# Kernel optimization log

Measured on AMD Instinct MI355X. Metric: run time of the kernel, lower is better.

The kernel has to match this reference:

```python
import jax, jax.numpy as jnp
from jax import lax

D_MODEL = 1024
BATCH = 4
SEQ = 8192
DEPTH = 2

GRID_W = 64
CTX_LEN = 256
N_MIXERS = 2
CHUNK = 128
D_FF = 2816
FFN_RES = 0.5
NORM_EPS = 1e-6
N_MOD = 9

M_HEADS = 8
M_DK = D_MODEL // 16
M_DV = D_MODEL // M_HEADS
M_QK = M_HEADS * M_DK
M_V = M_HEADS * M_DV
CONV_W = 5
M_IN = 2 * M_QK + 2 * M_V + 4 * M_HEADS
M_INIT = -1e30

R_HEADS = 4
R_DK = D_MODEL // R_HEADS
R_DV = 2 * R_DK
R_QK = R_HEADS * R_DK
R_V = R_HEADS * R_DV
R_IN = 2 * R_QK + 2 * R_V
ROPE_BASE = 10000.0

N_A = (DEPTH + 1) // 2
N_B = DEPTH // 2


F32 = jnp.float32


def rmsnorm(h, g):
    hf = h.astype(F32)
    y = hf * lax.rsqrt(jnp.mean(hf * hf, axis=-1, keepdims=True) + NORM_EPS)
    return (y * g.astype(F32)).astype(h.dtype)


def modnorm(h, g, mod, j):
    return rmsnorm(h, g) * (1 + mod[:, :, 3 * j + 1]) + mod[:, :, 3 * j]


def swiglu(h, w13, w2):
    a, b = jnp.split(h @ w13, 2, axis=-1)
    return (jax.nn.silu(a) * b) @ w2


def half_ffn(h, mod, g, w13, w2, j):
    return h + FFN_RES * mod[:, :, 3 * j + 2] * swiglu(modnorm(h, g, mod, j), w13, w2)


def to_heads(a, n_heads):
    B, T, _ = a.shape
    return a.reshape(B, T, n_heads, -1).transpose(0, 2, 1, 3)


def head_norm(o):
    mu = jnp.mean(o, axis=-1, keepdims=True)
    var = jnp.mean(jnp.square(o - mu), axis=-1, keepdims=True)
    o = (o - mu) * lax.rsqrt(var + NORM_EPS)
    B, H, T, d = o.shape
    return o.transpose(0, 2, 1, 3).reshape(B, T, H * d)


def to_chunks(a):
    B, H, T = a.shape[:3]
    a = a.reshape(B, H, T // CHUNK, CHUNK, *a.shape[3:])
    return jnp.moveaxis(a, 2, 0)


def from_chunks(a):
    a = jnp.moveaxis(a, 0, 2)
    return a.reshape(a.shape[0], a.shape[1], -1, *a.shape[4:])


def centred_dwconv(a, w):
    C = a.shape[-1]
    return lax.conv_general_dilated(
        a, w[:, None, :].astype(a.dtype), window_strides=(1,),
        padding=[(CONV_W // 2, CONV_W // 2)],
        dimension_numbers=("NWC", "WIO", "NWC"), feature_group_count=C)


def run_bidirectional(scan_fw, scan_bw, ctx_fw, ctx_bw, lat_fw, lat_bw, init):
    flip = lambda xs: tuple(jnp.flip(a, axis=2) for a in xs)
    oc_f, st_f = scan_fw(ctx_fw, init)
    ox_f, _ = scan_fw(lat_fw, st_f)
    oc_b, st_b = scan_bw(flip(ctx_bw), init)
    ox_b, _ = scan_bw(flip(lat_bw), st_b)
    return oc_f + jnp.flip(oc_b, axis=2), ox_f + jnp.flip(ox_b, axis=2)


def mlstm_scan(inputs, state):
    tri = jnp.tril(jnp.ones((CHUNK, CHUNK), dtype=bool))

    def step(carry, inp):
        C, n, m = carry
        q, k, v, ig, lf = inp
        b = jnp.cumsum(lf, axis=-1)
        a = b + m[..., None]
        d = jnp.where(tri, b[..., :, None] - b[..., None, :] + ig[..., None, :], -jnp.inf)
        m_t = jnp.maximum(a, jnp.max(d, axis=-1))
        w_inter = jnp.exp(a - m_t)
        s = jnp.einsum("bhtd,bhsd->bhts", q, k) * jnp.exp(d - m_t[..., None])
        num = w_inter[..., None] * jnp.einsum("bhtd,bhde->bhte", q, C) + jnp.einsum("bhts,bhse->bhte", s, v)
        den = w_inter * jnp.einsum("bhtd,bhd->bht", q, n) + jnp.sum(s, axis=-1)
        h = num / jnp.maximum(jnp.abs(den), jnp.exp(-m_t))[..., None]
        g_prev = b[..., -1] + m
        g_s = b[..., -1:] - b + ig
        m_new = jnp.maximum(g_prev, jnp.max(g_s, axis=-1))
        w_prev = jnp.exp(g_prev - m_new)
        w_s = jnp.exp(g_s - m_new[..., None])
        C = w_prev[..., None, None] * C + jnp.einsum("bhs,bhsd,bhse->bhde", w_s, k, v)
        n = w_prev[..., None] * n + jnp.einsum("bhs,bhsd->bhd", w_s, k)
        return (C, n, m_new), h

    state, h = lax.scan(step, state, tuple(to_chunks(a) for a in inputs))
    return from_chunks(h), state


def retention_scan(inputs, R, lg):
    pos = jnp.arange(CHUNK, dtype=F32)
    diff = pos[:, None] - pos[None, :]
    dec = jnp.exp(jnp.where(diff >= 0, diff[None] * lg[:, None, None], -jnp.inf))
    xi = jnp.exp((pos[None] + 1.0) * lg[:, None])
    zeta = jnp.exp((CHUNK - 1.0 - pos)[None] * lg[:, None])
    g_chunk = jnp.exp(CHUNK * lg)

    def step(R, inp):
        q, k, v = inp
        s = jnp.einsum("bhtd,bhsd->bhts", q, k) * dec
        o = jnp.einsum("bhts,bhse->bhte", s, v) + jnp.einsum("bhtd,bhde->bhte", q, R) * xi[..., None]
        R = g_chunk[:, None, None] * R + jnp.einsum("bhsd,bhse->bhde", k * zeta[..., None], v)
        return R, o

    R, o = lax.scan(step, R, tuple(to_chunks(a) for a in inputs))
    return from_chunks(o), R


def axial_rope(a, rows):
    n_pairs = a.shape[-1] // 2
    n_f = n_pairs // 2
    inv = jnp.power(ROPE_BASE, -jnp.arange(n_f, dtype=F32) / n_f)
    row = jnp.broadcast_to(jnp.arange(rows, dtype=F32)[:, None], (rows, GRID_W)).reshape(-1)
    col = jnp.broadcast_to(jnp.arange(GRID_W, dtype=F32)[None, :], (rows, GRID_W)).reshape(-1)
    ang = jnp.concatenate([row[:, None] * inv, col[:, None] * inv], axis=-1)
    cos, sin = jnp.cos(ang), jnp.sin(ang)
    ap = a.reshape(*a.shape[:-1], n_pairs, 2)
    ae, ao = ap[..., 0], ap[..., 1]
    return jnp.stack([ae * cos - ao * sin, ae * sin + ao * cos], axis=-1).reshape(a.shape)


def mlstm_mixer(hc, hx, w_in, gate_b, conv_w, norm_g, w_out, with_ctx_out):
    def project(h):
        B, T, _ = h.shape
        u = h @ w_in
        qk, v, o, gates = jnp.split(u, [2 * M_QK, 2 * M_QK + M_V, 2 * M_QK + 2 * M_V], axis=-1)
        qk = jax.nn.silu(centred_dwconv(qk, conv_w))
        q, k = jnp.split(qk, 2, axis=-1)
        q = to_heads(q, M_HEADS).astype(F32)
        k = to_heads(k, M_HEADS).astype(F32) * (M_DK ** -0.5)
        v = to_heads(v, M_HEADS).astype(F32)
        g = (gates + gate_b).astype(F32).reshape(B, T, 4, M_HEADS).transpose(2, 0, 3, 1)
        fw = (q, k, v, g[0], jax.nn.log_sigmoid(g[1]))
        bw = (q, k, v, g[2], jax.nn.log_sigmoid(g[3]))
        return fw, bw, o

    c_fw, c_bw, oc = project(hc)
    x_fw, x_bw, ox = project(hx)
    B = hx.shape[0]
    init = (jnp.zeros((B, M_HEADS, M_DK, M_DV), F32), jnp.zeros((B, M_HEADS, M_DK), F32),
            jnp.full((B, M_HEADS), M_INIT, F32))
    hc_sum, hx_sum = run_bidirectional(mlstm_scan, mlstm_scan, c_fw, c_bw, x_fw, x_bw, init)

    def out(hs, o, ref):
        y = head_norm(hs) * norm_g.astype(F32) * jax.nn.sigmoid(o.astype(F32))
        return y.astype(ref.dtype) @ w_out

    yx = out(hx_sum, ox, hx)
    yc = out(hc_sum, oc, hc) if with_ctx_out else None
    return yx, yc


def retention_mixer(hc, hx, rows, w_in, decay_logit, norm_g, w_out, with_ctx_out):
    def project(h, rope):
        u = h @ w_in
        q, k, v, g = jnp.split(u, [R_QK, 2 * R_QK, 2 * R_QK + R_V], axis=-1)
        q = to_heads(q, R_HEADS).astype(F32)
        k = to_heads(k, R_HEADS).astype(F32) * (R_DK ** -0.5)
        v = to_heads(v, R_HEADS).astype(F32)
        if rope:
            q, k = axial_rope(q, rows), axial_rope(k, rows)
        return (q, k, v), g

    lg = jax.nn.log_sigmoid(decay_logit.astype(F32))
    c_in, gc = project(hc, False)
    x_in, gx = project(hx, True)
    B = hx.shape[0]
    init = jnp.zeros((B, R_HEADS, R_DK, R_DV), F32)
    scan_fw = lambda inp, st: retention_scan(inp, st, lg[0])
    scan_bw = lambda inp, st: retention_scan(inp, st, lg[1])
    oc_sum, ox_sum = run_bidirectional(scan_fw, scan_bw, c_in, c_in, x_in, x_in, init)

    def out(o, g, ref):
        y = head_norm(o) * norm_g.astype(F32) * jax.nn.silu(g.astype(F32))
        return y.astype(ref.dtype) @ w_out

    yx = out(ox_sum, gx, hx)
    yc = out(oc_sum, gc, hc) if with_ctx_out else None
    return yx, yc


def setup_inputs(seed: int = 0) -> dict:
    key = jax.random.key(seed)
    ks = jax.random.split(key, 20)
    nrm = lambda k, shape, s: jax.random.normal(k, shape, F32) * s
    x = nrm(ks[0], (BATCH, SEQ, D_MODEL), 1.0)
    c = nrm(ks[1], (BATCH, D_MODEL), 1.0)
    ctx = nrm(ks[2], (BATCH, CTX_LEN, D_MODEL), 1.0)
    c_ctx = nrm(ks[3], (D_MODEL,), 1.0)
    mod_w = nrm(ks[4], (DEPTH, D_MODEL, N_MOD * D_MODEL), 0.5 * D_MODEL ** -0.5)
    mod_b = nrm(ks[5], (DEPTH, N_MOD * D_MODEL), 0.01)
    norm_g = 1.0 + nrm(ks[6], (DEPTH, 3, D_MODEL), 0.01)
    ffn_w13 = nrm(ks[7], (DEPTH, 2, D_MODEL, 2 * D_FF), D_MODEL ** -0.5)
    ffn_w2 = nrm(ks[8], (DEPTH, 2, D_FF, D_MODEL), D_FF ** -0.5)
    m_w_in = nrm(ks[9], (N_A, D_MODEL, M_IN), D_MODEL ** -0.5)
    f_bias = jnp.linspace(3.0, 6.0, M_HEADS, dtype=F32)
    zero_h = jnp.zeros((M_HEADS,), F32)
    m_gate_b = jnp.concatenate([zero_h, f_bias, zero_h, f_bias]) + nrm(ks[10], (N_A, 4 * M_HEADS), 0.1)
    m_conv_w = nrm(ks[11], (N_A, CONV_W, 2 * M_QK), CONV_W ** -0.5)
    m_norm_g = 1.0 + nrm(ks[12], (N_A, M_V), 0.01)
    m_w_out = nrm(ks[13], (N_A, M_V, D_MODEL), M_V ** -0.5)
    r_w_in = nrm(ks[14], (N_B, D_MODEL, R_IN), D_MODEL ** -0.5)
    decay0 = jnp.log(jnp.exp2(5.0 + jnp.arange(R_HEADS, dtype=F32)) - 1.0)
    r_decay = decay0 + nrm(ks[15], (N_B, 2, R_HEADS), 0.05)
    r_norm_g = 1.0 + nrm(ks[16], (N_B, R_V), 0.01)
    r_w_out = nrm(ks[17], (N_B, R_V, D_MODEL), R_V ** -0.5)
    final_g = 1.0 + nrm(ks[18], (D_MODEL,), 0.01)
    return {"x": x, "c": c, "ctx": ctx, "c_ctx": c_ctx, "mod_w": mod_w, "mod_b": mod_b,
            "norm_g": norm_g, "ffn_w13": ffn_w13, "ffn_w2": ffn_w2, "m_w_in": m_w_in,
            "m_gate_b": m_gate_b, "m_conv_w": m_conv_w, "m_norm_g": m_norm_g, "m_w_out": m_w_out,
            "r_w_in": r_w_in, "r_decay": r_decay, "r_norm_g": r_norm_g, "r_w_out": r_w_out,
# ... rest of the reference not shown
```

## Files before the change

### kernel.hip

```cpp
#include <hip/hip_runtime.h>
#include <hip/hip_cooperative_groups.h>
#include <cstdio>
#include <cstring>
namespace cg = cooperative_groups;

typedef unsigned short u16;
typedef short bf16x8 __attribute__((ext_vector_type(8)));
typedef short s16x4 __attribute__((ext_vector_type(4)));
typedef float f32x4 __attribute__((ext_vector_type(4)));
typedef unsigned u32x4 __attribute__((ext_vector_type(4)));
typedef unsigned u32x2 __attribute__((ext_vector_type(2)));
#define LAS __attribute__((address_space(3)))
typedef LAS unsigned char* ldsp;

#define NT 33792
#define NL 32768
#define LDS_BYTES 155648

enum { PH_INIT = 0, PH_NORM, PH_GEMM, PH_MCONV, PH_MA, PH_MB, PH_MC, PH_RA, PH_RB, PH_RC, PH_FINAL, PH_NOP };
enum { EPI_SWIGLU = 0, EPI_RESID, EPI_MLSTM_U, EPI_RET_U, EPI_GATE };

struct Phase { int type, M, N, K; int i0, i1; float f0; int pad; const void* A; const void* B; void* O; const void* X; };
#define MAXPH 56
#ifndef SPLITF
#define SPLITF 1
#endif
#define NSPL (SPLITF ? 11 : 0)
#ifndef DUP_TYPES
#define DUP_TYPES 0u
#endif
#ifndef DUP_EPIS
#define DUP_EPIS 0u
#endif
struct Ctx {
  const float *x, *c, *ctx, *c_ctx, *mod_w, *mod_b, *norm_g, *w13, *w2, *m_w_in, *m_gate_b, *m_conv_w, *m_norm_g, *m_w_out, *r_w_in, *r_decay, *r_norm_g, *r_w_out, *final_g;
  float* out; float* modv; float* rope; float* gates; float* mst_n; float* mst_s; float* xr;
  u16* hb; u16* wb; u16* big; u16* y; unsigned* bar; float* part; float* part2;
};
struct Params { Ctx c; int nph; int pad; Phase ph[MAXPH]; };

typedef __bf16 bf16x2_t __attribute__((ext_vector_type(2)));
__device__ __forceinline__ u16 f2bf(float f) { return __builtin_bit_cast(u16, (__bf16)f); }
__device__ __forceinline__ float bf2f(u16 b) { return __uint_as_float(((unsigned)b) << 16); }
__device__ __forceinline__ unsigned pack2(float a, float b) { bf16x2_t v; v[0] = (__bf16)a; v[1] = (__bf16)b; return __builtin_bit_cast(unsigned, v); }
__device__ __forceinline__ float lo2f(unsigned w) { return __uint_as_float(w << 16); }
__device__ __forceinline__ float hi2f(unsigned w) { return __uint_as_float(w & 0xffff0000u); }
__device__ __forceinline__ float4 ldnt4(const float4* p) { const f32x4 v = __builtin_nontemporal_load((const f32x4*)p); return make_float4(v[0], v[1], v[2], v[3]); }
__device__ __forceinline__ void stnt4(float4* p, float4 v) { f32x4 t; t[0] = v.x; t[1] = v.y; t[2] = v.z; t[3] = v.w; __builtin_nontemporal_store(t, (f32x4*)p); }
__device__ __forceinline__ float siluf(float a) { return a * __builtin_amdgcn_rcpf(1.f + __expf(-a)); }
__device__ __forceinline__ float sigmf(float a) { return __builtin_amdgcn_rcpf(1.f + __expf(-a)); }
__device__ __forceinline__ float logsig(float a) { return fminf(a, 0.f) - log1pf(expf(-fabsf(a))); }

__device__ __forceinline__ bf16x8 frag_row(ldsp base, int pitch, int idx0, int k0, int lane) {
  return *(const LAS bf16x8*)(base + (idx0 + (lane & 15)) * pitch + (k0 + 8 * (lane >> 4)) * 2);
}
__device__ __forceinline__ bf16x8 frag_tr(ldsp base, int pitch, int idx0, int k0, int lane) {
  const int g = lane >> 4, li = lane & 15, q = li >> 2, p = li & 3;
  ldsp a = base + (k0 + 8 * g + q) * pitch + (idx0 + 4 * p) * 2;
  s16x4 lo = __builtin_amdgcn_ds_read_tr16_b64_v4i16((LAS s16x4*)a);
  s16x4 hi = __builtin_amdgcn_ds_read_tr16_b64_v4i16((LAS s16x4*)(a + 4 * pitch));
  bf16x8 r; r[0] = lo[0]; r[1] = lo[1]; r[2] = lo[2]; r[3] = lo[3]; r[4] = hi[0]; r[5] = hi[1]; r[6] = hi[2]; r[7] = hi[3]; return r;
}
#define MFMA16(a, b, c) __builtin_amdgcn_mfma_f32_16x16x32_bf16((a), (b), (c), 0, 0, 0)
__device__ __forceinline__ float shx(float v, int m, int lane) { return __int_as_float(__builtin_amdgcn_ds_bpermute((lane ^ m) << 2, __float_as_int(v))); }
__device__ __forceinline__ float shup(float v, int d, int lane, float ident) { const int src = lane - d; const float r = __int_as_float(__builtin_amdgcn_ds_bpermute(src << 2, __float_as_int(v))); return src >= 0 ? r : ident; }
__device__ __forceinline__ float shdn(float v, int d, int lane, float ident) { const int src = lane + d; const float r = __int_as_float(__builtin_amdgcn_ds_bpermute(src << 2, __float_as_int(v))); return src < 64 ? r : ident; }
__device__ __forceinline__ float lane63(float v) { return __int_as_float(__builtin_amdgcn_readlane(__float_as_int(v), 63)); }
__device__ __forceinline__ float red16l(float v, int lane) { v += shx(v, 1, lane); v += shx(v, 2, lane); v += shx(v, 4, lane); v += shx(v, 8, lane); return v; }

namespace pg8 {
constexpr int BM = 256, BK = 64, HALF = 128, HTB = HALF * BK * 2, NXCD = 8, WGM = 8;
__device__ __forceinline__ int lds_byte(int r, int c) { const int st = (r >> 4) * 2 + (c >> 5), rr = r & 15, cc = c & 31, ob = rr * 64 + cc * 2; return st * 1024 + (ob ^ (((ob >> 9) & 1) << 5)); }
__device__ __forceinline__ void stage_rc(int b, int& R, int& C) { const int st = b / 1024, sb = b % 1024, swz = sb ^ (((sb >> 9) & 1) << 5); R = (st >> 1) * 16 + swz / 64; C = (st & 1) * 32 + (swz % 64) / 2; }
struct Unit { int pm, pn, k0, nt, at; };
struct StaticOrder {
  int nM, nN, nwg, G, c, nsplit, nsu, ntf;
  __device__ void init(int M, int N, int K, int split, int G_, int c_) { nM = M / BM; nN = N / BM; nsplit = 0; nsu = 0; ntf = K / BK;
    if (split) { nM = NL / BM; nsplit = K / 256; nsu = (M / BM - nM) * nN * nsplit; }
    nwg = nM * nN; G = G_; c = c_; }
  __device__ bool next(int i, Unit& u) const {
    const long L = (long)i * G + c;
    int pm = 0, pn = 0, k0 = 0, nt = ntf, at = 0; bool ok = true;
    if (L >= nwg) {
      const long s = L - nwg;
      if (s >= nsu) ok = false;
      else { const int ks = (int)(s % nsplit), r = (int)(s / nsplit); pn = r % nN; pm = nM + r / nN; k0 = ks * 256; nt = 4; at = ks + 1; }
    } else {
      int wgid = (int)L; { const int q = nwg / NXCD, r = nwg % NXCD, xcd = wgid % NXCD, off = wgid / NXCD; wgid = (xcd < r ? xcd * (q + 1) : r * (q + 1) + (xcd - r) * q) + off; }
      const int nig = WGM * nN, gid = wgid / nig, fm = gid * WGM, gsz = (nM - fm) < WGM ? (nM - fm) : WGM;
      pm = fm + ((wgid % nig) % gsz); pn = (wgid % nig) / gsz;
    }
    u.pm = pm; u.pn = pn; u.k0 = k0; u.nt = nt; u.at = at; return ok;
  }
};
}

__device__ __forceinline__ int perm32(int rho) { const int n = rho >> 4, i = rho & 15; return 8 * (i >> 2) + 4 * n + (i & 3); }
__device__ __forceinline__ void epi_apply(const Phase& ph, const Ctx& c, const f32x4 (&acc)[2][2][4][2], int pm, int pn, int at, int wr, int wc, int fr, int fq) {
  const int row0 = pm * 256 + wr * 64 + fr;
  const int epi = ph.i0;
  if (epi == EPI_SWIGLU) {
    u16* O = (u16*)ph.O;
    const int hc = pn * 128 + wc * 32 + fq * 8;
#pragma unroll
    for (int ai = 0; ai < 2; ++ai)
#pragma unroll
      for (int m = 0; m < 4; ++m) {
        const size_t row = row0 + ai * 128 + m * 16;
        const f32x4 a0 = acc[ai][0][m][0], b0 = acc[ai][1][m][0], a1 = acc[ai][0][m][1], b1 = acc[ai][1][m][1];
        u32x4 o; o.x = pack2(siluf(a0[0]) * b0[0], siluf(a0[1]) * b0[1]); o.y = pack2(siluf(a0[2]) * b0[2], siluf(a0[3]) * b0[3]);
        o.z = pack2(siluf(a1[0]) * b1[0], siluf(a1[1]) * b1[1]); o.w = pack2(siluf(a1[2]) * b1[2], siluf(a1[3]) * b1[3]);
        *(u32x4*)(O + row * 2816 + hc) = o;
      }
  } else if (epi == EPI_RESID) {
    float* X = (float*)ph.O; const float* gate = (const float*)ph.X; const float f0 = ph.f0;
    const int r256 = pm * 256; const int set = r256 < NL ? (r256 >> 13) : 4;
    const float* Xs = ((ph.i1 & 2) && r256 < NL) ? c.x : (const float*)X;
    gate += (size_t)set * 9216;
    if (at) {
      float* P = ((ph.i1 & 4) ? c.part2 : c.part) + ((size_t)(at - 1) * 1024 - NL) * 1024;
#pragma unroll
      for (int bj = 0; bj < 2; ++bj)
#pragma unroll
        for (int n = 0; n < 2; ++n) {
          const int col = pn * 256 + bj * 128 + wc * 32 + n * 16 + fq * 4;
#pragma unroll
          for (int ai = 0; ai < 2; ++ai)
#pragma unroll
            for (int m = 0; m < 4; ++m) { const size_t row = row0 + ai * 128 + m * 16; *(f32x4*)(P + row * 1024 + col) = acc[ai][bj][m][n]; }
        }
    } else {
#pragma unroll
      for (int bj = 0; bj < 2; ++bj)
#pragma unroll
        for (int n = 0; n < 2; ++n) {
          const int col = pn * 256 + bj * 128 + wc * 32 + n * 16 + fq * 4;
          const f32x4 g = *(const f32x4*)(gate + col);
#pragma unroll
          for (int ai = 0; ai < 2; ++ai)
#pragma unroll
            for (int m = 0; m < 4; ++m) {
              const size_t row = row0 + ai * 128 + m * 16;
              f32x4 xv = *(const f32x4*)(Xs + row * 1024 + col); const f32x4 a = acc[ai][bj][m][n];
              xv[0] += f0 * g[0] * a[0]; xv[1] += f0 * g[1] * a[1]; xv[2] += f0 * g[2] * a[2]; xv[3] += f0 * g[3] * a[3];
              *(f32x4*)(X + row * 1024 + col) = xv;
            }
        }
    }
  } else if (epi == EPI_MLSTM_U) {
    if (pn < 12) {
      u16* O = (u16*)ph.O;
#pragma unroll
      for (int ai = 0; ai < 2; ++ai)
#pragma unroll
        for (int m = 0; m < 4; ++m) {
          const size_t row = row0 + ai * 128 + m * 16;
#pragma unroll
          for (int bj = 0; bj < 2; ++bj) {
            const int col = pn * 256 + bj * 128 + wc * 32 + fq * 8; const f32x4 a0 = acc[ai][bj][m][0], a1 = acc[ai][bj][m][1];
            u32x4 o; o.x = pack2(a0[0], a0[1]); o.y = pack2(a0[2], a0[3]); o.z = pack2(a1[0], a1[1]); o.w = pack2(a1[2], a1[3]);
            *(u32x4*)(O + row * 3072 + col) = o;
          }
        }
    } else if (wc == 0) {
      float* G = c.gates; const float* gb = c.m_gate_b;
#pragma unroll
      for (int n = 0; n < 2; ++n) {
        const int col = fq * 8 + n * 4; const f32x4 b = *(const f32x4*)(gb + col);
#pragma unroll
        for (int ai = 0; ai < 2; ++ai)
#pragma unroll
          for (int m = 0; m < 4; ++m) {
            const size_t row = row0 + ai * 128 + m * 16; const f32x4 a = acc[ai][0][m][n];
            f32x4 o; o[0] = a[0] + b[0]; o[1] = a[1] + b[1]; o[2] = a[2] + b[2]; o[3] = a[3] + b[3];
            *(f32x4*)(G + row * 32 + col) = o;
          }
      }
    }
  } else if (epi == EPI_RET_U) {
    u16* O = (u16*)ph.O; const float* rope = c.rope;
    const bool dorope = (pn < 4) && (pm * 256 < NL);
#pragma unroll
    for (int ai = 0; ai < 2; ++ai)
#pragma unroll
      for (int m = 0; m < 4; ++m) {
        const size_t row = row0 + ai * 128 + m * 16; const int t = (int)(row & 8191);
#pragma unroll
        for (int bj = 0; bj < 2; ++bj) {
          const int col = pn * 256 + bj * 128 + wc * 32 + fq * 8; f32x4 a0 = acc[ai][bj][m][0], a1 = acc[ai][bj][m][1];
          if (dorope) {
            const int p0 = (col & 255) >> 1;
            const f32x4 c0 = *(const f32x4*)(rope + ((size_t)t * 128 + p0) * 2), c1 = *(const f32x4*)(rope + ((size_t)t * 128 + p0) * 2 + 4);
            const float e0 = a0[0] * c0[0] - a0[1] * c0[1], o0 = a0[0] * c0[1] + a0[1] * c0[0];
            const float e1 = a0[2] * c0[2] - a0[3] * c0[3], o1 = a0[2] * c0[3] + a0[3] * c0[2];
            const float e2 = a1[0] * c1[0] - a1[1] * c1[1], o2 = a1[0] * c1[1] + a1[1] * c1[0];
            const float e3 = a1[2] * c1[2] - a1[3] * c1[3], o3 = a1[2] * c1[3] + a1[3] * c1[2];
            a0[0] = e0; a0[1] = o0; a0[2] = e1; a0[3] = o1; a1[0] = e2; a1[1] = o2; a1[2] = e3; a1[3] = o3;
          }
          u32x4 o; o.x = pack2(a0[0], a0[1]); o.y = pack2(a0[2], a0[3]); o.z = pack2(a1[0], a1[1]); o.w = pack2(a1[2], a1[3]);
          *(u32x4*)(O + row * 2048 + col) = o;
        }
      }
  } else {
    u16* O = (u16*)ph.O;
#pragma unroll
    for (int ai = 0; ai < 2; ++ai)
#pragma unroll
      for (int m = 0; m < 4; ++m) {
        const size_t row = row0 + ai * 128 + m * 16;
#pragma unroll
        for (int bj = 0; bj < 2; ++bj) {
          const int col = pn * 256 + bj * 128 + wc * 32 + fq * 8; const f32x4 a0 = acc[ai][bj][m][0], a1 = acc[ai][bj][m][1];
          u32x4* yp = (u32x4*)(O + row * 2048 + col); u32x4 yv = *yp;
          yv.x = pack2(lo2f(yv.x) * siluf(a0[0]), hi2f(yv.x) * siluf(a0[1])); yv.y = pack2(lo2f(yv.y) * siluf(a0[2]), hi2f(yv.y) * siluf(a0[3]));
          yv.z = pack2(lo2f(yv.z) * siluf(a1[0]), hi2f(yv.z) * siluf(a1[1])); yv.w = pack2(lo2f(yv.w) * siluf(a1[2]), hi2f(yv.w) * siluf(a1[3]));
// ... 297 lines not shown
    f32x4 acc[4];
#pragma unroll
    for (int n = 0; n < 4; ++n) acc[n] = (f32x4){0.f, 0.f, 0.f, 0.f};
#pragma unroll
    for (int k0 = 0; k0 < 128; k0 += 32) {
      const bf16x8 a = frag_tr(sV, 272, wid * 16, k0, lane);
#pragma unroll
      for (int n = 0; n < 4; ++n) { const bf16x8 bb = frag_tr(sK, 144, n * 16, k0, lane); acc[n] = MFMA16(a, bb, acc[n]); }
    }
    u16* dst = mc + (size_t)(sq * 66 + cs) * 8192;
#pragma unroll
    for (int n = 0; n < 4; ++n)
#pragma unroll
      for (int r = 0; r < 4; ++r) dst[(wid * 16 + 4 * (lane >> 4) + r) * 64 + n * 16 + (lane & 15)] = f2bf(acc[n][r]);
    { float s = 0.f;
#pragma unroll
      for (int p = 0; p < 16; ++p) s += bf2f(*(LAS u16*)(sK + (wid * 16 + p) * 144 + lane * 2));
      sf[384 + wid * 64 + lane] = s; }
    __syncthreads();
    if (tid < 64) { float s = 0.f;
#pragma unroll
      for (int w8 = 0; w8 < 8; ++w8) s += sf[384 + w8 * 64 + tid];
      c.mst_n[(size_t)(sq * 66 + cs) * 64 + tid] = s; }
    __syncthreads();
  }
}

__device__ void phase_mb(const Ctx& c) {
  int tid = threadIdx.x; asm volatile("" : "+v"(tid));
  u16* mc = c.big + MPRE_ELEMS;
  for (int item = blockIdx.x; item < 64 * 8; item += gridDim.x) {
    const int sq = item >> 3, slab = item & 7;
    unsigned* p = (unsigned*)(mc + (size_t)sq * 66 * 8192 + slab * 1024 + tid * 2);
    const bool nth = (slab == 0 && tid < 64);
    float* np = c.mst_n + (size_t)sq * 66 * 64 + tid;
    float m = -1e30f, c0 = 0.f, c1 = 0.f, cn = 0.f;
#pragma unroll 1
    for (int cb = 0; cb < 66; cb += 11) {
      unsigned loc[11]; float nl[11], bl[11], ml[11];
#pragma unroll
      for (int q = 0; q < 11; ++q) { const int cs = cb + q; loc[q] = 0u; nl[q] = 0.f; bl[q] = 0.f; ml[q] = 0.f;
        if (cs < 65) { loc[q] = p[(size_t)cs * 4096]; bl[q] = c.mst_s[4224 + sq * 66 + cs]; ml[q] = c.mst_s[sq * 66 + cs]; if (nth) nl[q] = np[cs * 64]; } }
#pragma unroll
      for (int q = 0; q < 11; ++q) { const int cs = cb + q;
        p[(size_t)cs * 4096] = pack2(c0, c1);
        if (nth) np[cs * 64] = cn;
        if (slab == 0 && tid == 0) c.mst_s[8448 + sq * 66 + cs] = m;
        if (cs < 65) {
          const float mn = fmaxf(bl[q] + m, ml[q]); const float wp = __expf(bl[q] + m - mn), wl = __expf(ml[q] - mn);
          c0 = wp * c0 + wl * lo2f(loc[q]); c1 = wp * c1 + wl * hi2f(loc[q]); cn = wp * cn + wl * nl[q]; m = mn;
        } }
    }
  }
}

__device__ void phase_mc(ldsp lds, const Ctx& c) {
  int tid = threadIdx.x; asm volatile("" : "+v"(tid)); const int wid = tid >> 6, lane = tid & 63;
  ldsp sQ = lds, sK = lds + 18432, sV = lds + 36864, sP = lds + 71680, sC0 = lds + 106496, sC1 = lds + 124928;
  LAS float* sf = (LAS float*)(lds + 143360);
  const u16* pre = c.big; const u16* mc = c.big + MPRE_ELEMS;
  for (int item = blockIdx.x; item < 4 * 8 * 66; item += gridDim.x) {
    const int j = item % 66; const int bh = item / 66; const int h = bh & 7, b = bh >> 3;
    const int row0 = j < 2 ? NL + b * 256 + j * 128 : b * 8192 + (j - 2) * 128;
    const int csf = j, csb = j < 2 ? 1 - j : 67 - j;
    const int sqf = b * 8 + h, sqb = 32 + b * 8 + h;
    const int d2 = tid >> 7, po = tid & 127;
    if (wid < 2) {
      const int dd = wid;
      const float* gp = c.gates + (size_t)(row0 + 2 * lane) * 32 + dd * 16 + h;
      const float ig0 = gp[0], lf0 = logsig(gp[8]), ig1 = gp[32], lf1 = logsig(gp[40]);
      const float s2 = lf0 + lf1; float inc = s2;
#pragma unroll
      for (int d = 1; d < 64; d <<= 1) inc += shup(inc, d, lane, 0.f);
      const float total = lane63(inc); const float ex = inc - s2;
      const float bb0 = dd ? total - ex : ex + lf0;
      const float bb1 = dd ? total - ex - lf0 : ex + s2;
      const float e0 = ig0 - bb0, e1 = ig1 - bb1, e01 = fmaxf(e0, e1);
      const float mpre = c.mst_s[8448 + (dd ? sqb * 66 + csb : sqf * 66 + csf)];
      float pm0, pm1;
      if (!dd) { float P = e01;
#pragma unroll
        for (int d = 1; d < 64; d <<= 1) P = fmaxf(P, shup(P, d, lane, -3.0e38f));
        const float xp = shup(P, 1, lane, -3.0e38f); pm0 = fmaxf(xp, e0); pm1 = fmaxf(xp, e01); }
      else { float S = e01;
#pragma unroll
        for (int d = 1; d < 64; d <<= 1) S = fmaxf(S, shdn(S, d, lane, -3.0e38f));
        const float xs = shdn(S, 1, lane, -3.0e38f); pm1 = fmaxf(xs, e1); pm0 = fmaxf(xs, e01); }
      const float M0 = fmaxf(mpre, pm0), M1 = fmaxf(mpre, pm1);
      const int o = dd * 128 + 2 * lane;
      sf[768 + o] = bb0; sf[769 + o] = bb1; sf[256 + o] = e0; sf[257 + o] = e1; sf[512 + o] = M0; sf[513 + o] = M1;
      sf[1024 + o] = __expf(mpre - M0); sf[1025 + o] = __expf(mpre - M1);
    }
    if (tid >= 256 && tid < 384) { const int q = tid - 256; const int d3 = q >> 6, dd = q & 63; sf[1536 + q] = c.mst_n[(size_t)(d3 ? sqb * 66 + csb : sqf * 66 + csf) * 64 + dd]; }
    { const int row = tid >> 2, part = tid & 3;
      const u16* qp = c.hb + (size_t)(row0 + row) * 1024 + h * 64 + part * 16;
#pragma unroll
      for (int q = 0; q < 2; ++q) { *(LAS u32x4*)(sQ + row * 144 + part * 32 + q * 16) = *(const u32x4*)(qp + q * 8); *(LAS u32x4*)(sK + row * 144 + part * 32 + q * 16) = *(const u32x4*)(qp + 512 + q * 8); }
      const u16* vp = pre + (size_t)(row0 + row) * 3072 + 1024 + h * 128 + part * 32;
#pragma unroll
      for (int q = 0; q < 4; ++q) *(LAS u32x4*)(sV + row * 272 + part * 64 + q * 16) = *(const u32x4*)(vp + q * 8);
      const u16* cf = mc + (size_t)(sqf * 66 + csf) * 8192 + row * 64 + part * 16; const u16* cb = mc + (size_t)(sqb * 66 + csb) * 8192 + row * 64 + part * 16;
#pragma unroll
      for (int q = 0; q < 2; ++q) { *(LAS u32x4*)(sC0 + row * 144 + part * 32 + q * 16) = *(const u32x4*)(cf + q * 8); *(LAS u32x4*)(sC1 + row * 144 + part * 32 + q * 16) = *(const u32x4*)(cb + q * 8); }
    }
    __syncthreads();
    { const int row = tid >> 2, part = tid & 3; float qf = 0.f, qb = 0.f;
#pragma unroll
      for (int q = 0; q < 2; ++q) { const u32x4 u = *(const LAS u32x4*)(sQ + row * 144 + part * 32 + q * 16); const int d0 = part * 16 + q * 8;
        const float v0 = lo2f(u.x), v1 = hi2f(u.x), v2 = lo2f(u.y), v3 = hi2f(u.y), v4 = lo2f(u.z), v5 = hi2f(u.z), v6 = lo2f(u.w), v7 = hi2f(u.w);
        qf += v0 * sf[1536 + d0] + v1 * sf[1537 + d0] + v2 * sf[1538 + d0] + v3 * sf[1539 + d0] + v4 * sf[1540 + d0] + v5 * sf[1541 + d0] + v6 * sf[1542 + d0] + v7 * sf[1543 + d0];
        qb += v0 * sf[1600 + d0] + v1 * sf[1601 + d0] + v2 * sf[1602 + d0] + v3 * sf[1603 + d0] + v4 * sf[1604 + d0] + v5 * sf[1605 + d0] + v6 * sf[1606 + d0] + v7 * sf[1607 + d0]; }
      qf += shx(qf, 1, lane); qf += shx(qf, 2, lane); qb += shx(qb, 1, lane); qb += shx(qb, 2, lane);
      if (part == 0) { sf[1280 + row] = qf; sf[1408 + row] = qb; } }
    f32x4 accS[8];
#pragma unroll
    for (int n = 0; n < 8; ++n) accS[n] = (f32x4){0.f, 0.f, 0.f, 0.f};
#pragma unroll
    for (int k0 = 0; k0 < 64; k0 += 32) {
      const bf16x8 a = frag_row(sQ, 144, wid * 16, k0, lane);
#pragma unroll
      for (int n = 0; n < 8; ++n) { const bf16x8 bb = frag_row(sK, 144, n * 16, k0, lane); accS[n] = MFMA16(a, bb, accS[n]); }
    }
    __syncthreads();
    f32x4 hs[8];
#pragma unroll
    for (int n = 0; n < 8; ++n) hs[n] = (f32x4){0.f, 0.f, 0.f, 0.f};
    const int tb = wid * 16 + 4 * (lane >> 4), sl = lane & 15;
#pragma unroll 1
    for (int dir = 0; dir < 2; ++dir) {
      float rs[4] = {0.f, 0.f, 0.f, 0.f}; float Mt[4];
#pragma unroll
      for (int r = 0; r < 4; ++r) Mt[r] = sf[512 + dir * 128 + tb + r];
#pragma unroll
      for (int n = 0; n < 8; ++n) { const int s = n * 16 + sl; const float es = sf[256 + dir * 128 + s];
#pragma unroll
        for (int r = 0; r < 4; ++r) { const int t = tb + r; const bool in = dir ? (s >= t) : (s <= t);
          const float pv = in ? accS[n][r] * __expf(es - Mt[r]) : 0.f; rs[r] += pv; *(LAS u16*)(sP + t * 272 + s * 2) = f2bf(pv); } }
#pragma unroll
      for (int r = 0; r < 4; ++r) rs[r] = red16l(rs[r], lane);
      float wi4[4], inv4[4];
#pragma unroll
      for (int r = 0; r < 4; ++r) { const int t = tb + r; const float wi = sf[1024 + dir * 128 + t];
        const float den = wi * sf[1280 + dir * 128 + t] + rs[r]; const float mt = sf[768 + dir * 128 + t] + Mt[r];
        wi4[r] = wi; inv4[r] = 1.f / fmaxf(fabsf(den), __expf(-mt)); }
      ldsp sC = dir ? sC1 : sC0;
#pragma unroll
      for (int eh = 0; eh < 2; ++eh) {
        f32x4 a1[4], a2[4];
#pragma unroll
        for (int n = 0; n < 4; ++n) { a1[n] = (f32x4){0.f, 0.f, 0.f, 0.f}; a2[n] = (f32x4){0.f, 0.f, 0.f, 0.f}; }
#pragma unroll
        for (int k0 = 0; k0 < 128; k0 += 32) { const bf16x8 a = frag_row(sP, 272, wid * 16, k0, lane);
#pragma unroll
          for (int n = 0; n < 4; ++n) { const bf16x8 bb = frag_tr(sV, 272, (eh * 4 + n) * 16, k0, lane); a1[n] = MFMA16(a, bb, a1[n]); } }
#pragma unroll
        for (int k0 = 0; k0 < 64; k0 += 32) { const bf16x8 a = frag_row(sQ, 144, wid * 16, k0, lane);
#pragma unroll
          for (int n = 0; n < 4; ++n) { const bf16x8 bb = frag_row(sC, 144, (eh * 4 + n) * 16, k0, lane); a2[n] = MFMA16(a, bb, a2[n]); } }
#pragma unroll
        for (int r = 0; r < 4; ++r)
#pragma unroll
          for (int n = 0; n < 4; ++n) hs[eh * 4 + n][r] += (a1[n][r] + wi4[r] * a2[n][r]) * inv4[r];
      }
    }
#pragma unroll
    for (int r = 0; r < 4; ++r) {
      float s = 0.f;
#pragma unroll
      for (int n = 0; n < 8; ++n) s += hs[n][r];
      const float mu = red16l(s, lane) * (1.f / 128.f); float v = 0.f;
#pragma unroll
      for (int n = 0; n < 8; ++n) { const float d = hs[n][r] - mu; v += d * d; }
      const float rstd = rsqrtf(red16l(v, lane) * (1.f / 128.f) + 1e-6f);
      const size_t row = row0 + tb + r;
#pragma unroll
      for (int n = 0; n < 8; ++n) { const int e = h * 128 + n * 16 + sl;
        const float og = bf2f(pre[row * 3072 + 2048 + e]);
        c.y[row * 1024 + e] = f2bf((hs[n][r] - mu) * rstd * c.m_norm_g[e] * sigmf(og)); }
    }
    __syncthreads();
  }
}

#define RUQ_ELEMS ((size_t)NT * 2048)
__device__ __forceinline__ float ret_lg(const Ctx& c, int dir, int h) { return logsig(c.r_decay[dir * 4 + h]); }

__device__ void phase_ra(ldsp lds, const Phase& ph, const Ctx& c) {
  int tid = threadIdx.x; asm volatile("" : "+v"(tid)); const int wid = tid >> 6, lane = tid & 63;
  ldsp sV = lds; ldsp sK = lds + 64 * 272;
  const u16* uq = c.big; u16* rst = c.big + RUQ_ELEMS; const int hp = ph.i0;
  for (int item = blockIdx.x; item < 1024; item += gridDim.x) {
    const int eq = item & 3, J = (item >> 2) & 15, hl = (item >> 6) & 1, b = (item >> 7) & 3, dir = item >> 9;
    const int sq = (dir * 4 + b) * 2 + hl; const float lg = ret_lg(c, dir, hp * 2 + hl);
    int row0, L; if (J == 0) { row0 = NL + b * 256; L = 256; } else { L = 512; row0 = b * 8192 + (dir ? 16 - J : J - 1) * 512; }
    f32x4 acc[16];
#pragma unroll
    for (int n = 0; n < 16; ++n) acc[n] = (f32x4){0.f, 0.f, 0.f, 0.f};
    const u16* vp = uq + (size_t)(row0 + (tid >> 4)) * 2048 + 1024 + hl * 512 + eq * 128 + (tid & 15) * 8;
    const u16* kp = uq + (size_t)(row0 + (tid >> 5)) * 2048 + 512 + hl * 256 + (tid & 31) * 8;
    u32x4 pv[2], pk[4];
#pragma unroll
    for (int q = 0; q < 2; ++q) pv[q] = *(const u32x4*)(vp + (size_t)q * 32 * 2048);
#pragma unroll
    for (int q = 0; q < 4; ++q) pk[q] = *(const u32x4*)(kp + (size_t)q * 16 * 2048);
    __syncthreads();
#pragma unroll 1
    for (int s0 = 0; s0 < L; s0 += 64) {
      {
#pragma unroll
        for (int q = 0; q < 2; ++q) *(LAS u32x4*)(sV + (q * 32 + (tid >> 4)) * 272 + (tid & 15) * 16) = pv[q];
#pragma unroll
        for (int q = 0; q < 4; ++q) { const int krow = q * 16 + (tid >> 5); const int o = s0 + krow; const float z = __expf(lg * (float)(dir ? o : L - 1 - o)); const u32x4 u = pk[q]; u32x4 w;
          w.x = pack2(lo2f(u.x) * z, hi2f(u.x) * z); w.y = pack2(lo2f(u.y) * z, hi2f(u.y) * z); w.z = pack2(lo2f(u.z) * z, hi2f(u.z) * z); w.w = pack2(lo2f(u.w) * z, hi2f(u.w) * z);
          *(LAS u32x4*)(sK + krow * 528 + (tid & 31) * 16) = w; }
      }
      if (s0 + 64 < L) {
        const size_t adv = (size_t)(s0 + 64) * 2048;
#pragma unroll
        for (int q = 0; q < 2; ++q) pv[q] = *(const u32x4*)(vp + adv + (size_t)q * 32 * 2048);
#pragma unroll
        for (int q = 0; q < 4; ++q) pk[q] = *(const u32x4*)(kp + adv + (size_t)q * 16 * 2048);
      }
      __syncthreads();
#pragma unroll
      for (int k0 = 0; k0 < 64; k0 += 32) { const bf16x8 a = frag_tr(sV, 272, wid * 16, k0, lane);
#pragma unroll
        for (int n = 0; n < 16; ++n) { const bf16x8 bb = frag_tr(sK, 528, n * 16, k0, lane); acc[n] = MFMA16(a, bb, acc[n]); } }
      __syncthreads();
    }
    u16* dst = rst + (size_t)(sq * 16 + J) * 131072 + (size_t)(eq * 128 + wid * 16 + 4 * (lane >> 4)) * 256 + (lane & 15);
#pragma unroll
    for (int n = 0; n < 16; ++n)
#pragma unroll
      for (int r = 0; r < 4; ++r) dst[r * 256 + n * 16] = f2bf(acc[n][r]);
  }
}

__device__ void phase_rb(const Phase& ph, const Ctx& c) {
  int tid = threadIdx.x; asm volatile("" : "+v"(tid)); u16* rst = c.big + RUQ_ELEMS; const int hp = ph.i0;
  for (int item = blockIdx.x; item < 16 * 32; item += gridDim.x) {
    const int sq = item >> 5, slab = item & 31; const int hl = sq & 1, dir = sq >> 3;
    const float g512 = __expf(512.f * ret_lg(c, dir, hp * 2 + hl));
    u32x4* p = (u32x4*)(rst + (size_t)sq * 16 * 131072 + slab * 4096 + tid * 8);
    float cr[8];
#pragma unroll
    for (int q = 0; q < 8; ++q) cr[q] = 0.f;
    u32x4 uu[16];
#pragma unroll
    for (int J = 0; J < 16; ++J) uu[J] = p[(size_t)J * 16384];
#pragma unroll
    for (int J = 0; J < 16; ++J) {
      const u32x4 u = uu[J];
      cr[0] = g512 * cr[0] + lo2f(u.x); cr[1] = g512 * cr[1] + hi2f(u.x); cr[2] = g512 * cr[2] + lo2f(u.y); cr[3] = g512 * cr[3] + hi2f(u.y);
      cr[4] = g512 * cr[4] + lo2f(u.z); cr[5] = g512 * cr[5] + hi2f(u.z); cr[6] = g512 * cr[6] + lo2f(u.w); cr[7] = g512 * cr[7] + hi2f(u.w);
      u32x4 o; o.x = pack2(cr[0], cr[1]); o.y = pack2(cr[2], cr[3]); o.z = pack2(cr[4], cr[5]); o.w = pack2(cr[6], cr[7]);
      p[(size_t)J * 16384] = o;
    }
  }
}

__device__ __forceinline__ bf16x8 scale_frag(bf16x8 a, float s) {
  bf16x8 r;
#pragma unroll
  for (int q = 0; q < 8; ++q) r[q] = (short)f2bf(bf2f((u16)a[q]) * s);
  return r;
}

__device__ void phase_rc(ldsp lds, const Phase& ph, const Ctx& c) {
  int tid = threadIdx.x; asm volatile("" : "+v"(tid)); const int wid = tid >> 6, lane = tid & 63;
  ldsp sQ = lds, sKP = lds + 67584, sV = lds + 102400;
  const u16* uq = c.big; const u16* rst = c.big + RUQ_ELEMS; const int hp = ph.i0;
  for (int item = blockIdx.x; item < 512; item += gridDim.x) {
    const int i = item & 3, Jo = (item >> 2) & 15, hl = (item >> 6) & 1, b = item >> 7;
    const int h = hp * 2 + hl; const float lgf = ret_lg(c, 0, h), lgb = ret_lg(c, 1, h);
    const int rowb = b * 8192 + Jo * 512;
    const unsigned kofs = (unsigned)((rowb + (tid >> 4)) * 2048 + 512 + hl * 256 + (tid & 15) * 8);
    const unsigned vofs = (unsigned)((rowb + (tid >> 6)) * 2048 + 1024 + hl * 512 + (tid & 63) * 8);
    const unsigned rofs = (unsigned)((tid >> 2) * 256 + (tid & 3) * 8);
    const u16* rs0 = rst + (size_t)(((0 * 4 + b) * 2 + hl) * 16 + Jo) * 131072;
    const u16* rs1 = rst + (size_t)(((1 * 4 + b) * 2 + hl) * 16 + (15 - Jo)) * 131072;
#define kbase (uq + kofs)
#define vbase (uq + vofs)
#define rbase0 (rs0 + rofs)
#define rbase1 (rs1 + rofs)
    const unsigned dK = (unsigned)((tid >> 4) * 272 + (tid & 15) * 16), dV = (unsigned)((tid >> 6) * 1040 + (tid & 63) * 16), dR = (unsigned)((tid >> 2) * 80 + (tid & 3) * 16);
    constexpr int KQ = 32 * 2048, VQ = 8 * 2048, RQ = 128 * 256, KD = 32 * 272, VD = 8 * 1040, RD = 128 * 80;
    u32x4 pf[4];
#pragma unroll
    for (int q = 0; q < 4; ++q) pf[q] = *(const u32x4*)(kbase + q * KQ);
    { const int row = tid >> 5, ch = tid & 31; const u16* qp = uq + (size_t)(rowb + i * 128 + row) * 2048 + hl * 256 + ch * 8;
#pragma unroll
      for (int q = 0; q < 8; ++q) *(LAS u32x4*)(sQ + (q * 16 + row) * 528 + ch * 16) = *(const u32x4*)(qp + (size_t)q * 16 * 2048); }
    f32x4 acc[32];
#pragma unroll
    for (int n = 0; n < 32; ++n) acc[n] = (f32x4){0.f, 0.f, 0.f, 0.f};
    const int tb = wid * 16 + 4 * (lane >> 4), sl = lane & 15;
#pragma unroll 1
    for (int j = 0; j < 4; ++j) {
      f32x4 accS[8];
#pragma unroll
      for (int n = 0; n < 8; ++n) accS[n] = (f32x4){0.f, 0.f, 0.f, 0.f};
#pragma unroll 1
      for (int dh = 0; dh < 2; ++dh) {
        __syncthreads();
#pragma unroll
        for (int q = 0; q < 4; ++q) *(LAS u32x4*)(sKP + dK + q * KD) = pf[q];
        { const u16* src = dh == 0 ? kbase + (size_t)j * 128 * 2048 + 128 : vbase + (size_t)(j * 128) * 2048; const int qs = dh == 0 ? KQ : VQ;
#pragma unroll
          for (int q = 0; q < 4; ++q) pf[q] = *(const u32x4*)(src + q * qs); }
        __syncthreads();
#pragma unroll
        for (int k0 = 0; k0 < 128; k0 += 32) { const bf16x8 a = frag_row(sQ, 528, wid * 16, dh * 128 + k0, lane);
#pragma unroll
          for (int n = 0; n < 8; ++n) { const bf16x8 bb = frag_row(sKP, 272, n * 16, k0, lane); accS[n] = MFMA16(a, bb, accS[n]); } }
      }
      __syncthreads();
#pragma unroll
      for (int n = 0; n < 8; ++n) { const int os = j * 128 + n * 16 + sl;
#pragma unroll
        for (int r = 0; r < 4; ++r) { const int t = tb + r; const int df = i * 128 + t - os;
          float w = 0.f; if (df >= 0) w += __expf(lgf * (float)df); if (df <= 0) w += __expf(-lgb * (float)df);
          *(LAS u16*)(sKP + t * 272 + (n * 16 + sl) * 2) = f2bf(accS[n][r] * w); } }
#pragma unroll 1
      for (int s4 = 0; s4 < 4; ++s4) {
        __syncthreads();
#pragma unroll
        for (int q = 0; q < 4; ++q) *(LAS u32x4*)(sV + dV + q * VD) = pf[q];
        { const u16* src = s4 < 3 ? vbase + (size_t)(j * 128 + (s4 + 1) * 32) * 2048 : (j < 3 ? kbase + (size_t)(j + 1) * 128 * 2048 : rbase0); const int qs = s4 < 3 ? VQ : (j < 3 ? KQ : RQ);
#pragma unroll
          for (int q = 0; q < 4; ++q) pf[q] = *(const u32x4*)(src + q * qs); }
        __syncthreads();
        const bf16x8 a = frag_row(sKP, 272, wid * 16, s4 * 32, lane);
#pragma unroll
        for (int n = 0; n < 32; ++n) { const bf16x8 bb = frag_tr(sV, 1040, n * 16, 0, lane); acc[n] = MFMA16(a, bb, acc[n]); }
      }
    }
#pragma unroll 1
    for (int dir = 0; dir < 2; ++dir) {
      const int off = i * 128 + wid * 16 + sl;
      const float xi = dir ? __expf(lgb * (float)(512 - off)) : __expf(lgf * (float)(off + 1));
#pragma unroll 1
      for (int ds = 0; ds < 8; ++ds) {
        __syncthreads();
#pragma unroll
        for (int q = 0; q < 4; ++q) *(LAS u32x4*)(sV + dR + q * RD) = pf[q];
        if (ds < 7 || dir == 0) { const u16* src = ds < 7 ? (dir ? rbase1 : rbase0) + (ds + 1) * 32 : rbase1;
#pragma unroll
          for (int q = 0; q < 4; ++q) pf[q] = *(const u32x4*)(src + q * RQ); }
        __syncthreads();
        const bf16x8 a = scale_frag(frag_row(sQ, 528, wid * 16, ds * 32, lane), xi);
#pragma unroll
        for (int n = 0; n < 32; ++n) { const bf16x8 bb = frag_row(sV, 80, n * 16, 0, lane); acc[n] = MFMA16(a, bb, acc[n]); }
      }
    }
#undef kbase
#undef vbase
#undef rbase0
#undef rbase1
#pragma unroll
    for (int r = 0; r < 4; ++r) {
      float s = 0.f;
#pragma unroll
      for (int n = 0; n < 32; ++n) s += acc[n][r];
      const float mu = red16l(s, lane) * (1.f / 512.f); float v = 0.f;
#pragma unroll
      for (int n = 0; n < 32; ++n) { const float d = acc[n][r] - mu; v += d * d; }
      const float rstd = rsqrtf(red16l(v, lane) * (1.f / 512.f) + 1e-6f);
      const size_t row = rowb + i * 128 + tb + r;
#pragma unroll
      for (int n = 0; n < 32; ++n) { const int e = h * 512 + n * 16 + sl; c.y[row * 2048 + e] = f2bf((acc[n][r] - mu) * rstd * c.r_norm_g[e]); }
    }
    __syncthreads();
  }
}

#define XB_TMO      128
#define XB_XCNT(j)  (256  + 64 * (j))
#define XB_XSUB(j)  (1280 + 64 * (j))
#define XB_XGEN(j)  (2304 + 64 * (j))
#define XB_TOP      3328
#define XB_TOPGEN   3392
#define XCD_BAR_WORDS 3456
#define XB_SPIN_CAP (1u << 18)
__device__ __forceinline__ unsigned xb_ld(unsigned* p)              { return __hip_atomic_load(p, __ATOMIC_RELAXED, __HIP_MEMORY_SCOPE_AGENT); }
__device__ __forceinline__ unsigned xb_add(unsigned* p, unsigned v) { return __hip_atomic_fetch_add(p, v, __ATOMIC_RELAXED, __HIP_MEMORY_SCOPE_AGENT); }
__device__ __forceinline__ unsigned xb_xcc_id() { return (unsigned)__builtin_amdgcn_s_getreg((3 << 11) | 20) & 0xFu; }
#define XB_SPIN(cond, bar) do { unsigned _sp = 0; while (cond) { __builtin_amdgcn_s_sleep(1); \
    if ((++_sp & 255u) == 0u) { if (xb_ld(&(bar)[XB_TMO])) break; if (_sp > XB_SPIN_CAP) { atomicAdd(&(bar)[XB_TMO], 1u); break; } } } } while (0)
struct XcdBarrier { unsigned* bar; unsigned x; volatile LAS unsigned* st; };
__device__ __forceinline__ XcdBarrier xcd_barrier_post(unsigned* bar, volatile LAS unsigned* st) {
    XcdBarrier b; b.bar = bar; b.x = xb_xcc_id(); b.st = st;
    if (threadIdx.x == 0) (void)xb_add(&bar[XB_XCNT(b.x)], 1u);
    return b;
}
__device__ __forceinline__ void xcd_barrier_complete(unsigned* bar, unsigned x, unsigned& nloc, unsigned& nx) {
    const unsigned G = gridDim.x * gridDim.y * gridDim.z;
    unsigned sum, cnt, mine, sp = 0u;
    for (;;) {
        sum = 0u; cnt = 0u; mine = 0u;
#pragma unroll
        for (unsigned j = 0; j < 16; ++j) { const unsigned c = xb_ld(&bar[XB_XCNT(j)]); sum += c; cnt += (c > 0u) ? 1u : 0u; mine = (j == x) ? c : mine; }
        if (sum == G) break;
        __builtin_amdgcn_s_sleep(1);
        if ((++sp & 255u) == 0u) { if (xb_ld(&bar[XB_TMO])) break; if (sp > XB_SPIN_CAP) { atomicAdd(&bar[XB_TMO], 1u); break; } }
    }
    nloc = mine > 0u ? mine : 1u; nx = cnt > 0u ? cnt : 1u;
}
__device__ __forceinline__ void xcd_barrier(const XcdBarrier& b) {
    asm volatile("s_waitcnt vmcnt(0)" ::: "memory");
    __syncthreads();
    if (threadIdx.x == 0) {
        unsigned* bar = b.bar;
        __builtin_amdgcn_s_waitcnt(0);
        unsigned nloc = b.st[0], nx = b.st[1];
        if (nloc == 0u) { xcd_barrier_complete(bar, b.x, nloc, nx); b.st[0] = nloc; b.st[1] = nx; }
        const unsigned old = xb_add(&bar[XB_XSUB(b.x)], 1u);
        const unsigned gen = old / nloc;
        if (old + 1u == (gen + 1u) * nloc) {
            __builtin_amdgcn_fence(__ATOMIC_RELEASE, "agent");
            asm volatile("s_waitcnt vmcnt(0)" ::: "memory");
            const unsigned og = xb_add(&bar[XB_TOP], 1u);
            const unsigned tg = og / nx;
            if (og + 1u == (tg + 1u) * nx) xb_add(&bar[XB_TOPGEN], 1u);
            else XB_SPIN(xb_ld(&bar[XB_TOPGEN]) == tg, bar);
            __builtin_amdgcn_fence(__ATOMIC_ACQUIRE, "agent");
            xb_add(&bar[XB_XGEN(b.x)], 1u);
            asm volatile("s_waitcnt vmcnt(0)" ::: "memory");
        } else {
            XB_SPIN(xb_ld(&bar[XB_XGEN(b.x)]) == gen, bar);
            __builtin_amdgcn_fence(__ATOMIC_ACQUIRE, "agent");
            asm volatile("s_waitcnt vmcnt(0)" ::: "memory");
        }
    }
    __syncthreads();
}

__global__ void __launch_bounds__(512) fwd_megakernel(Params p) {
  extern __shared__ __attribute__((aligned(16))) unsigned char shm[];
  ldsp lds = (ldsp)shm;
  cg::grid_group grid = cg::this_grid();
  volatile LAS unsigned* xst = (volatile LAS unsigned*)(lds + LDS_BYTES - 16);
  if (threadIdx.x == 0) { xst[0] = 0u; xst[1] = 0u; }
  __syncthreads();
  const XcdBarrier xb = xcd_barrier_post(p.c.bar, xst);
#pragma unroll 1
  for (int pi = 0; pi < p.nph; ++pi) {
    const Phase& ph = p.ph[pi];
    switch (ph.type) {
      case PH_INIT:
#ifndef NO_INIT
      phase_init(lds, p.c);
#endif
      break;
      case PH_NORM:
#ifndef NO_NORM
      phase_norm(lds, ph, p.c);
#endif
      break;
      case PH_GEMM:
#ifndef NO_GEMM
      gemm_phase(lds, ph, p.c);
#endif
      break;
      case PH_MCONV:
#ifndef NO_MCONV
      phase_mconv(p.c);
#endif
      break;
      case PH_MA:
#ifndef NO_MA
      phase_ma(lds, p.c);
#endif
      break;
      case PH_MB:
#ifndef NO_MB
      phase_mb(p.c);
#endif
      break;
      case PH_MC:
#ifndef NO_MC
      phase_mc(lds, p.c);
#endif
      break;
      case PH_RA:
#ifndef NO_RA
      phase_ra(lds, ph, p.c);
#endif
      break;
      case PH_RB:
#ifndef NO_RB
      phase_rb(ph, p.c);
#endif
      break;
      case PH_RC:
#ifndef NO_RC
      phase_rc(lds, ph, p.c);
#endif
      break;
      case PH_FINAL: phase_final(p.c); break;
      default: break;
    }
    if (pi == 0) grid.sync(); else xcd_barrier(xb);
  }
}

static void add_phase(Params& P, int type, int M, int N, int K, int i0, int i1, float f0, int pad, const void* A, const void* B, void* O, const void* X) {
  const int reps = (((DUP_TYPES >> type) & 1u) && (type != PH_GEMM || ((DUP_EPIS >> i0) & 1u))) ? 2 : 1;
  for (int rep = 0; rep < reps; ++rep) {
  Phase& ph = P.ph[P.nph++]; ph.type = type; ph.M = M; ph.N = N; ph.K = K; ph.i0 = i0; ph.i1 = i1; ph.f0 = f0; ph.pad = pad; ph.A = A; ph.B = B; ph.O = O; ph.X = X;
  }
}

extern "C" void kernel_launch(void* const* d_in, const int* in_sizes, int n_in, void* d_out, int out_size, void* d_ws, size_t ws_size, hipStream_t stream) {
  static int grid_blocks = 0;
  if (!grid_blocks) {
    int dev = 0, cus = 0, per_cu = 0;
    hipGetDevice(&dev);
    hipDeviceGetAttribute(&cus, hipDeviceAttributeMultiprocessorCount, dev);
    hipFuncSetAttribute((const void*)fwd_megakernel, hipFuncAttributeMaxDynamicSharedMemorySize, LDS_BYTES);
    hipOccupancyMaxActiveBlocksPerMultiprocessor(&per_cu, (const void*)fwd_megakernel, 512, LDS_BYTES);
    if (per_cu < 1) per_cu = 1;
    grid_blocks = cus * per_cu;
  }
  Params P; memset(&P, 0, sizeof(P));
  Ctx& c = P.c;
// ... 61 lines not shown
```

Baseline: 5.259 ms.

## Software-pipeline LDS fragment loads against MFMAs and retile retention state GEMM

Adds a SWEEP macro that prefetches several B fragments from LDS ahead of each MFMA, with scheduling barriers, and applies it to the mLSTM and retention inner loops so LDS latency overlaps matrix ops. In phase_ra each wave now computes a 32x128 tile instead of 16x256, so every B fragment is reused by two A fragments and fewer LDS reads are issued. __syncthreads is replaced by a lighter barrier that waits only on LDS counters. Risks are higher register pressure from the prefetch buffers and a possible ordering issue if global-to-LDS traffic relied on the full fence.

```diff
diff --git a/kernel.hip b/kernel.hip
--- a/kernel.hip
+++ b/kernel.hip
@@ -61,6 +61,10 @@
   s16x4 hi = __builtin_amdgcn_ds_read_tr16_b64_v4i16((LAS s16x4*)(a + 4 * pitch));
   bf16x8 r; r[0] = lo[0]; r[1] = lo[1]; r[2] = lo[2]; r[3] = lo[3]; r[4] = hi[0]; r[5] = hi[1]; r[6] = hi[2]; r[7] = hi[3]; return r;
 }
+#define LDS_BAR() do { asm volatile("s_waitcnt lgkmcnt(0)" ::: "memory"); __builtin_amdgcn_s_barrier(); asm volatile("" ::: "memory"); } while (0)
+#define SWEEP(NT, DEPTH, FRAG, A, ACC) do { bf16x8 bq_[DEPTH]; \
+    _Pragma("unroll") for (int n_ = 0; n_ < DEPTH; ++n_) bq_[n_] = FRAG(n_); __builtin_amdgcn_sched_barrier(0); \
+    _Pragma("unroll") for (int n_ = 0; n_ < NT; ++n_) { const bf16x8 cur_ = bq_[n_ % DEPTH]; if (n_ + DEPTH < NT) bq_[n_ % DEPTH] = FRAG(n_ + DEPTH); ACC[n_] = MFMA16(A, cur_, ACC[n_]); __builtin_amdgcn_sched_barrier(0); } } while (0)
 #define MFMA16(a, b, c) __builtin_amdgcn_mfma_f32_16x16x32_bf16((a), (b), (c), 0, 0, 0)
 __device__ __forceinline__ float shx(float v, int m, int lane) { return __int_as_float(__builtin_amdgcn_ds_bpermute((lane ^ m) << 2, __float_as_int(v))); }
 __device__ __forceinline__ float shup(float v, int d, int lane, float ident) { const int src = lane - d; const float r = __int_as_float(__builtin_amdgcn_ds_bpermute(src << 2, __float_as_int(v))); return src >= 0 ? r : ident; }
@@ -664,11 +668,19 @@
 #pragma unroll
         for (int k0 = 0; k0 < 128; k0 += 32) { const bf16x8 a = frag_row(sP, 272, wid * 16, k0, lane);
 #pragma unroll
-          for (int n = 0; n < 4; ++n) { const bf16x8 bb = frag_tr(sV, 272, (eh * 4 + n) * 16, k0, lane); a1[n] = MFMA16(a, bb, a1[n]); } }
+
+#define FR_(n) frag_tr(sV, 272, (eh * 4 + (n)) * 16, k0, lane)
+          SWEEP(4, 4, FR_, a, a1);
+#undef FR_
+        }
 #pragma unroll
         for (int k0 = 0; k0 < 64; k0 += 32) { const bf16x8 a = frag_row(sQ, 144, wid * 16, k0, lane);
 #pragma unroll
-          for (int n = 0; n < 4; ++n) { const bf16x8 bb = frag_row(sC, 144, (eh * 4 + n) * 16, k0, lane); a2[n] = MFMA16(a, bb, a2[n]); } }
+
+#define FR_(n) frag_row(sC, 144, (eh * 4 + (n)) * 16, k0, lane)
+          SWEEP(4, 4, FR_, a, a2);
+#undef FR_
+        }
 #pragma unroll
         for (int r = 0; r < 4; ++r)
 #pragma unroll
@@ -715,7 +727,7 @@
     for (int q = 0; q < 2; ++q) pv[q] = *(const u32x4*)(vp + (size_t)q * 32 * 2048);
 #pragma unroll
     for (int q = 0; q < 4; ++q) pk[q] = *(const u32x4*)(kp + (size_t)q * 16 * 2048);
-    __syncthreads();
+    LDS_BAR();
 #pragma unroll 1
     for (int s0 = 0; s0 < L; s0 += 64) {
       {
@@ -733,18 +745,26 @@
 #pragma unroll
         for (int q = 0; q < 4; ++q) pk[q] = *(const u32x4*)(kp + adv + (size_t)q * 16 * 2048);
       }
-      __syncthreads();
-#pragma unroll
-      for (int k0 = 0; k0 < 64; k0 += 32) { const bf16x8 a = frag_tr(sV, 272, wid * 16, k0, lane);
-#pragma unroll
-        for (int n = 0; n < 16; ++n) { const bf16x8 bb = frag_tr(sK, 528, n * 16, k0, lane); acc[n] = MFMA16(a, bb, acc[n]); } }
-      __syncthreads();
-    }
-    u16* dst = rst + (size_t)(sq * 16 + J) * 131072 + (size_t)(eq * 128 + wid * 16 + 4 * (lane >> 4)) * 256 + (lane & 15);
-#pragma unroll
-    for (int n = 0; n < 16; ++n)
-#pragma unroll
-      for (int r = 0; r < 4; ++r) dst[r * 256 + n * 16] = f2bf(acc[n][r]);
+      LDS_BAR();
+#pragma unroll
+      for (int k0 = 0; k0 < 64; k0 += 32) { const bf16x8 a0 = frag_tr(sV, 272, (wid >> 1) * 32, k0, lane), a1 = frag_tr(sV, 272, (wid >> 1) * 32 + 16, k0, lane);
+        bf16x8 bq[4];
+#pragma unroll
+        for (int n = 0; n < 4; ++n) bq[n] = frag_tr(sK, 528, (wid & 1) * 128 + n * 16, k0, lane);
+        __builtin_amdgcn_sched_barrier(0);
+#pragma unroll
+        for (int n = 0; n < 8; ++n) { const bf16x8 cur = bq[n & 3]; if (n + 4 < 8) bq[n & 3] = frag_tr(sK, 528, (wid & 1) * 128 + (n + 4) * 16, k0, lane);
+          acc[n] = MFMA16(a0, cur, acc[n]); acc[8 + n] = MFMA16(a1, cur, acc[8 + n]); __builtin_amdgcn_sched_barrier(0); }
+      }
+      LDS_BAR();
+    }
+    u16* dst = rst + (size_t)(sq * 16 + J) * 131072 + (size_t)(eq * 128 + (wid >> 1) * 32 + 4 * (lane >> 4)) * 256 + (wid & 1) * 128 + (lane & 15);
+#pragma unroll
+    for (int mi = 0; mi < 2; ++mi)
+#pragma unroll
+      for (int n = 0; n < 8; ++n)
+#pragma unroll
+        for (int r = 0; r < 4; ++r) dst[(mi * 16 + r) * 256 + n * 16] = f2bf(acc[mi * 8 + n][r]);
   }
 }
 
@@ -814,19 +834,19 @@
       for (int n = 0; n < 8; ++n) accS[n] = (f32x4){0.f, 0.f, 0.f, 0.f};
 #pragma unroll 1
       for (int dh = 0; dh < 2; ++dh) {
-        __syncthreads();
+        LDS_BAR();
 #pragma unroll
         for (int q = 0; q < 4; ++q) *(LAS u32x4*)(sKP + dK + q * KD) = pf[q];
         { const u16* src = dh == 0 ? kbase + (size_t)j * 128 * 2048 + 128 : vbase + (size_t)(j * 128) * 2048; const int qs = dh == 0 ? KQ : VQ;
 #pragma unroll
           for (int q = 0; q < 4; ++q) pf[q] = *(const u32x4*)(src + q * qs); }
-        __syncthreads();
+        LDS_BAR();
 #pragma unroll
         for (int k0 = 0; k0 < 128; k0 += 32) { const bf16x8 a = frag_row(sQ, 528, wid * 16, dh * 128 + k0, lane);
 #pragma unroll
           for (int n = 0; n < 8; ++n) { const bf16x8 bb = frag_row(sKP, 272, n * 16, k0, lane); accS[n] = MFMA16(a, bb, accS[n]); } }
       }
-      __syncthreads();
+      LDS_BAR();
 #pragma unroll
       for (int n = 0; n < 8; ++n) { const int os = j * 128 + n * 16 + sl;
 #pragma unroll
@@ -835,16 +855,19 @@
           *(LAS u16*)(sKP + t * 272 + (n * 16 + sl) * 2) = f2bf(accS[n][r] * w); } }
 #pragma unroll 1
       for (int s4 = 0; s4 < 4; ++s4) {
-        __syncthreads();
+        LDS_BAR();
 #pragma unroll
         for (int q = 0; q < 4; ++q) *(LAS u32x4*)(sV + dV + q * VD) = pf[q];
         { const u16* src = s4 < 3 ? vbase + (size_t)(j * 128 + (s4 + 1) * 32) * 2048 : (j < 3 ? kbase + (size_t)(j + 1) * 128 * 2048 : rbase0); const int qs = s4 < 3 ? VQ : (j < 3 ? KQ : RQ);
 #pragma unroll
           for (int q = 0; q < 4; ++q) pf[q] = *(const u32x4*)(src + q * qs); }
-        __syncthreads();
+        LDS_BAR();
         const bf16x8 a = frag_row(sKP, 272, wid * 16, s4 * 32, lane);
 #pragma unroll
-        for (int n = 0; n < 32; ++n) { const bf16x8 bb = frag_tr(sV, 1040, n * 16, 0, lane); acc[n] = MFMA16(a, bb, acc[n]); }
+
+#define FR_(n) frag_tr(sV, 1040, (n) * 16, 0, lane)
+        SWEEP(32, 6, FR_, a, acc);
+#undef FR_
       }
     }
 #pragma unroll 1
@@ -853,16 +876,19 @@
       const float xi = dir ? __expf(lgb * (float)(512 - off)) : __expf(lgf * (float)(off + 1));
 #pragma unroll 1
       for (int ds = 0; ds < 8; ++ds) {
-        __syncthreads();
+        LDS_BAR();
 #pragma unroll
         for (int q = 0; q < 4; ++q) *(LAS u32x4*)(sV + dR + q * RD) = pf[q];
         if (ds < 7 || dir == 0) { const u16* src = ds < 7 ? (dir ? rbase1 : rbase0) + (ds + 1) * 32 : rbase1;
 #pragma unroll
           for (int q = 0; q < 4; ++q) pf[q] = *(const u32x4*)(src + q * RQ); }
-        __syncthreads();
+        LDS_BAR();
         const bf16x8 a = scale_frag(frag_row(sQ, 528, wid * 16, ds * 32, lane), xi);
 #pragma unroll
-        for (int n = 0; n < 32; ++n) { const bf16x8 bb = frag_row(sV, 80, n * 16, 0, lane); acc[n] = MFMA16(a, bb, acc[n]); }
+
+#define FR_(n) frag_row(sV, 80, (n) * 16, 0, lane)
+        SWEEP(32, 6, FR_, a, acc);
+#undef FR_
       }
     }
 #undef kbase
@@ -882,7 +908,7 @@
 #pragma unroll
       for (int n = 0; n < 32; ++n) { const int e = h * 512 + n * 16 + sl; c.y[row * 2048 + e] = f2bf((acc[n][r] - mu) * rstd * c.r_norm_g[e]); }
     }
-    __syncthreads();
+    LDS_BAR();
   }
 }
 
```

Measured after the change: 5.226 ms, median of 2. About the same (-0.6%).
